# Kernel optimization log

Hardware: AMD Instinct MI355X
Metric: run time of the kernel (lower is better)

## Reference

```python
import math
import jax, jax.numpy as jnp
from jax import lax
import numpy as np

D_MODEL = 4096
BATCH = 2
SEQ = 8192
DEPTH = 1

ATTN_GROUPS = ((128, 1), (512, 4), (2048, 16))
N_GROUPS = 3
ATTN_HEAD_DIM = 128
ATTN_HEADS_PER_GROUP = D_MODEL // 512
ATTN_BLOCK = 128
ATTN_QKV_WIDTH = N_GROUPS * ATTN_HEADS_PER_GROUP * ATTN_HEAD_DIM
ATTN_OUT_WIDTH = ATTN_HEADS_PER_GROUP * ATTN_HEAD_DIM
MLSTM_HEADS = 8
MLSTM_QK_DIM = D_MODEL // 16
MLSTM_V_DIM = D_MODEL // 8
MLSTM_QK_WIDTH = MLSTM_HEADS * MLSTM_QK_DIM
MLSTM_V_WIDTH = MLSTM_HEADS * MLSTM_V_DIM
MLSTM_CHUNK = 64
GATE_SOFTCAP = 15.0
D_FF = 4 * D_MODEL
RMS_EPS = 1e-6
NEG = -1e30
IN_SPLITS = (ATTN_QKV_WIDTH, ATTN_QKV_WIDTH, ATTN_QKV_WIDTH,
             MLSTM_QK_WIDTH, MLSTM_QK_WIDTH, MLSTM_V_WIDTH, MLSTM_V_WIDTH,
             MLSTM_HEADS, MLSTM_HEADS)
IN_WIDTH = sum(IN_SPLITS)


def rms_norm(x, g):
    x32 = x.astype(jnp.float32)
    y = x32 * lax.rsqrt(jnp.mean(x32 * x32, axis=-1, keepdims=True) + RMS_EPS)
    return (y * g.astype(jnp.float32)).astype(x.dtype)


def _alibi_slope_list(n):
    def pow2(m):
        start = 2.0 ** (-(2.0 ** -(math.log2(m) - 3)))
        return [start ** (i + 1) for i in range(m)]
    if math.log2(n).is_integer():
        return pow2(n)
    c = 2 ** math.floor(math.log2(n))
    return pow2(c) + _alibi_slope_list(2 * c)[0::2][: n - c]


def attn_alibi_slopes():
    s = sorted(_alibi_slope_list(N_GROUPS * ATTN_HEADS_PER_GROUP), reverse=True)
    return np.asarray(s, dtype=np.float32).reshape(N_GROUPS, ATTN_HEADS_PER_GROUP)


def dilated_window_attention(q, k, v, window, dilation, slopes):
    B, S, H, E = q.shape
    d = dilation
    w = window // d
    L = S // d
    nb = -(-L // ATTN_BLOCK)
    Lp = nb * ATTN_BLOCK

    def strided_blocks(t):
        t = t.astype(jnp.float32).reshape(B, L, d, H, E).transpose(0, 3, 2, 1, 4)
        t = jnp.pad(t, ((0, 0), (0, 0), (0, 0), (0, Lp - L), (0, 0)))
        return t.reshape(B, H, d, nb, ATTN_BLOCK, E)

    def with_prev_block(t):
        prev = jnp.pad(t, ((0, 0), (0, 0), (0, 0), (1, 0), (0, 0), (0, 0)))[:, :, :, :-1]
        return jnp.concatenate([prev, t], axis=4)

    qb = strided_blocks(q)
    kk = with_prev_block(strided_blocks(k))
    vv = with_prev_block(strided_blocks(v))
    scores = jnp.einsum('bhrnqe,bhrnke->bhrnqk', qb, kk) * (E ** -0.5)
    qi = jnp.arange(ATTN_BLOCK)
    ki = jnp.arange(2 * ATTN_BLOCK) - ATTN_BLOCK
    rel = qi[:, None] - ki[None, :]
    key_pos = (jnp.arange(nb) * ATTN_BLOCK)[:, None] + ki[None, :]
    valid = ((rel >= 0) & (rel <= w))[None] & (key_pos >= 0)[:, None, :]
    bias = -slopes[:, None, None] * (rel * d).astype(jnp.float32)[None]
    scores = scores + bias[:, None, None]
    scores = jnp.where(valid, scores, NEG)
    lse = jax.nn.logsumexp(scores, axis=-1)
    p = jnp.exp(scores - lse[..., None])
    out = jnp.einsum('bhrnqk,bhrnke->bhrnqe', p, vv)
    out = out.reshape(B, H, d, Lp, E)[:, :, :, :L].transpose(0, 3, 2, 1, 4).reshape(B, S, H, E)
    lse = lse.reshape(B, H, d, Lp)[..., :L].transpose(0, 3, 2, 1).reshape(B, S, H)
    return out, lse


def mlstm_chunkwise(q, k, v, log_i, log_f):
    B, S, H, K = q.shape
    V = v.shape[-1]
    Lc = MLSTM_CHUNK
    NC = S // Lc

    def vec_chunks(t):
        return t.astype(jnp.float32).reshape(B, NC, Lc, H, t.shape[-1]).transpose(1, 0, 3, 2, 4)

    def gate_chunks(t):
        return t.astype(jnp.float32).reshape(B, NC, Lc, H).transpose(1, 0, 3, 2)

    causal = jnp.tril(jnp.ones((Lc, Lc), dtype=bool))

    def step(carry, xs):
        C, n, m = carry
        qc, kc, vc, lic, lfc = xs
        b = jnp.cumsum(lfc, axis=-1)
        Dm = jnp.where(causal, b[..., :, None] - b[..., None, :] + lic[..., None, :], NEG)
        inter = b + m[..., None]
        m_t = jnp.maximum(inter, jnp.max(Dm, axis=-1))
        w_intra = jnp.exp(Dm - m_t[..., None])
        w_inter = jnp.exp(inter - m_t)
        A = w_intra * jnp.einsum('bhte,bhse->bhts', qc, kc)
        num = (w_inter[..., None] * jnp.einsum('bhte,bhev->bhtv', qc, C)
               + jnp.einsum('bhts,bhsv->bhtv', A, vc))
        den = w_inter * jnp.einsum('bhte,bhe->bht', qc, n) + jnp.sum(A, axis=-1)
        h = num / jnp.maximum(jnp.abs(den), jnp.exp(-m_t))[..., None]
        g = b[..., -1:] - b + lic
        m_new = jnp.maximum(b[..., -1] + m, jnp.max(g, axis=-1))
        decay = jnp.exp(b[..., -1] + m - m_new)
        wk = jnp.exp(g - m_new[..., None])
        C = decay[..., None, None] * C + jnp.einsum('bhs,bhse,bhsv->bhev', wk, kc, vc)
        n = decay[..., None] * n + jnp.einsum('bhs,bhse->bhe', wk, kc)
        return (C, n, m_new), h

    init = (jnp.zeros((B, H, K, V), jnp.float32),
            jnp.zeros((B, H, K), jnp.float32),
            jnp.full((B, H), NEG, jnp.float32))
    xs = (vec_chunks(q), vec_chunks(k), vec_chunks(v), gate_chunks(log_i), gate_chunks(log_f))
    _, hs = lax.scan(step, init, xs)
    return hs.transpose(1, 0, 3, 2, 4).reshape(B, S, H, V)


def softcap(t):
    return GATE_SOFTCAP * jnp.tanh(t / GATE_SOFTCAP)


def setup_inputs(seed: int = 0) -> dict:
    key = jax.random.key(seed)
    ks = jax.random.split(key, 16)
    nrm = jax.random.normal
    f32 = jnp.float32
    return {
        'x': nrm(ks[0], (BATCH, SEQ, D_MODEL), f32),
        'norm_mix_g': 1.0 + 0.02 * nrm(ks[1], (DEPTH, D_MODEL), f32),
        'w_in': nrm(ks[2], (DEPTH, D_MODEL, IN_WIDTH), f32) * D_MODEL ** -0.5,
        'b_igate': 0.1 * nrm(ks[3], (DEPTH, MLSTM_HEADS), f32),
        'b_fgate': jnp.linspace(3.0, 6.0, MLSTM_HEADS, dtype=f32)[None] + 0.1 * nrm(ks[4], (DEPTH, MLSTM_HEADS), f32),
        'mlstm_norm_g': 1.0 + 0.02 * nrm(ks[5], (DEPTH, MLSTM_V_WIDTH), f32),
        'w_attn_branch': nrm(ks[6], (DEPTH, ATTN_OUT_WIDTH, D_MODEL), f32) * ATTN_OUT_WIDTH ** -0.5,
        'w_mlstm_branch': nrm(ks[7], (DEPTH, MLSTM_V_WIDTH, D_MODEL), f32) * MLSTM_V_WIDTH ** -0.5,
        'w_gate': nrm(ks[8], (DEPTH, D_MODEL, 2 * D_MODEL), f32) * D_MODEL ** -0.5,
        'b_gate': 0.02 * nrm(ks[9], (DEPTH, 2 * D_MODEL), f32),
        'w_out': nrm(ks[10], (DEPTH, D_MODEL, D_MODEL), f32) * D_MODEL ** -0.5,
        'norm_mlp_g': 1.0 + 0.02 * nrm(ks[11], (DEPTH, D_MODEL), f32),
        'w_up': nrm(ks[12], (DEPTH, D_MODEL, D_FF), f32) * D_MODEL ** -0.5,
        'w_down': nrm(ks[13], (DEPTH, D_FF, D_MODEL), f32) * D_FF ** -0.5,
        'norm_final_g': 1.0 + 0.02 * nrm(ks[14], (D_MODEL,), f32),
    }


def reference(x, norm_mix_g, w_in, b_igate, b_fgate, mlstm_norm_g, w_attn_branch,
              w_mlstm_branch, w_gate, b_gate, w_out, norm_mlp_g, w_up, w_down, norm_final_g):
    B, S, _ = x.shape
    slopes = jnp.asarray(attn_alibi_slopes())
    split_at = [int(c) for c in np.cumsum(IN_SPLITS)[:-1]]
    h = x
    for layer in range(DEPTH):
        xn = rms_norm(h, norm_mix_g[layer])
        proj = xn @ w_in[layer]
        a_q, a_k, a_v, m_q, m_k, m_v, m_o, m_i, m_f = jnp.split(proj, split_at, axis=-1)

        gshape = (B, S, N_GROUPS, ATTN_HEADS_PER_GROUP, ATTN_HEAD_DIM)
        a_q, a_k, a_v = a_q.reshape(gshape), a_k.reshape(gshape), a_v.reshape(gshape)
        outs, lses = [], []
        for g, (window, dilation) in enumerate(ATTN_GROUPS):
            o_g, lse_g = dilated_window_attention(a_q[:, :, g], a_k[:, :, g], a_v[:, :, g],
                                                  window, dilation, slopes[g])
            outs.append(o_g)
            lses.append(lse_g)
        outs = jnp.stack(outs, axis=2)
        mix_w = jax.nn.softmax(jnp.stack(lses, axis=2), axis=2)
        attn = jnp.sum(mix_w[..., None] * outs, axis=2).reshape(B, S, ATTN_OUT_WIDTH).astype(x.dtype)

        q = m_q.reshape(B, S, MLSTM_HEADS, MLSTM_QK_DIM)
        k = m_k.reshape(B, S, MLSTM_HEADS, MLSTM_QK_DIM) * (MLSTM_QK_DIM ** -0.5)
        v = m_v.reshape(B, S, MLSTM_HEADS, MLSTM_V_DIM)
        log_i = softcap((m_i + b_igate[layer]).astype(jnp.float32))
        log_f = jax.nn.log_sigmoid(softcap((m_f + b_fgate[layer]).astype(jnp.float32)))
        ht = mlstm_chunkwise(q, k, v, log_i, log_f)
        ht = ht * lax.rsqrt(jnp.mean(ht * ht, axis=-1, keepdims=True) + RMS_EPS)
        ht = ht * mlstm_norm_g[layer].astype(jnp.float32).reshape(MLSTM_HEADS, MLSTM_V_DIM)
        mlstm = (ht.reshape(B, S, MLSTM_V_WIDTH) * jax.nn.sigmoid(m_o.astype(jnp.float32))).astype(x.dtype)

        br_a = attn @ w_attn_branch[layer]
        br_m = mlstm @ w_mlstm_branch[layer]
        gates = jax.nn.sigmoid(xn @ w_gate[layer] + b_gate[layer])
        g_a, g_m = jnp.split(gates, 2, axis=-1)
        h = h + (g_a * br_a + g_m * br_m) @ w_out[layer]

        hn = rms_norm(h, norm_mlp_g[layer])
        u = jnp.square(jax.nn.relu(hn @ w_up[layer]))
        h = h + u @ w_down[layer]
    return rms_norm(h, norm_final_g)
```

## Files before the change

kernel.hip:

```cpp
#include <hip/hip_runtime.h>
#include <cstdio>
#include <cstdint>
#define PG8_NA8 32

namespace pg8 {
#define PG8_LAS __attribute__((address_space(3)))
typedef unsigned short bf16_t;
typedef short bf16x8 __attribute__((ext_vector_type(8)));
typedef int i32x4v __attribute__((ext_vector_type(4)));
typedef int i32x8v __attribute__((ext_vector_type(8)));
__device__ __forceinline__ i32x8v cat8(const bf16x8& a, const bf16x8& b) { return __builtin_shufflevector(__builtin_bit_cast(i32x4v, a), __builtin_bit_cast(i32x4v, b), 0, 1, 2, 3, 4, 5, 6, 7); }
typedef float f32x4 __attribute__((ext_vector_type(4)));
typedef unsigned u32x4 __attribute__((ext_vector_type(4)));
constexpr int BM = 256, BK = 64, HALF = 128, HTB = HALF * BK * 2  , STAGE_BYTES = 8 * HTB, NXCD = 8, WGM = 8;

__host__ __device__ __forceinline__ int lds_byte(int r, int c) { const int st = (r >> 4) * 2 + (c >> 5), rr = r & 15, cc = c & 31, ob = rr * 64 + cc * 2; return st * 1024 + (ob ^ (((ob >> 9) & 1) << 5)); }
__host__ __device__ __forceinline__ void stage_rc(int b, int& R, int& C) { const int st = b / 1024, sb = b % 1024, swz = sb ^ (((sb >> 9) & 1) << 5); R = (st >> 1) * 16 + swz / 64; C = (st & 1) * 32 + (swz % 64) / 2; }
__host__ __device__ __forceinline__ int perm32(int rho) { const int n = rho >> 4, i = rho & 15; return 8 * (i >> 2) + 4 * n + (i & 3); }

struct Unit { int pm, pn; };
struct Gemm { const bf16_t* A; const bf16_t* Bt; int M, N, K; const float* sa = nullptr; const float* sb = nullptr; };

struct StaticOrder {
    int nM, nN, nwg, G, c, wgm, skip_lo, skip_n;
// ... 465 lines not shown
constexpr int BATCH = 2, T = 8192, D = 4096, M = BATCH * T, FF = 16384;
constexpr int NCAT = 29952;
constexpr int W_IN_LD = 21520;
constexpr float RMS_EPS = 1e-6f;

constexpr size_t MiB = 1u << 20;
constexpr size_t WS_CTL = 0, CTL_ZERO_BYTES = 1 * MiB;
constexpr size_t WS_IFG = 1 * MiB, WS_LSE = 2 * MiB;
constexpr size_t WS_WATT = 8 * MiB, WS_WMLS = 16 * MiB, WS_WOUT = 48 * MiB, WS_WCAT = 80 * MiB, WS_XN = 314 * MiB;
constexpr size_t WS_QKV = 442 * MiB, WS_MQ = 730 * MiB, WS_MK = 794 * MiB, WS_MV = 858 * MiB, WS_MO = 986 * MiB;
constexpr size_t WS_AO = 80 * MiB, WS_HRAW = 176 * MiB, WS_ATT = 464 * MiB, WS_MLS = 496 * MiB, WS_WUP = 1114 * MiB, WS_WDOWN = 1242 * MiB;
constexpr size_t WS_XN8 = 1114 * MiB, WS_WG8 = WS_WCAT + (size_t)256 * (68 - PG8_NA8) * D * 2;
constexpr size_t WS_T1 = 794 * MiB, WS_MERGED = 80 * MiB, WS_HG = 848 * MiB, WS_U = 336 * MiB, WS_END = 1370 * MiB;
static_assert(WS_WCAT + (size_t)NCAT * D * 2 <= WS_XN && WS_XN + (size_t)M * D * 2 <= WS_QKV && WS_QKV + 3 * (size_t)M * 3072 * 2 <= WS_MQ, "ws map 1");
static_assert(WS_U + (size_t)M * FF * 2 <= WS_HG && WS_HG + (size_t)M * D * 2 <= WS_MO && WS_ATT >= WS_QKV && WS_ATT + (size_t)M * 1024 <= WS_MLS && WS_MLS + (size_t)M * D <= WS_MQ && WS_WDOWN + (size_t)D * FF * 2 <= WS_END && WS_MO + (size_t)M * D * 2 <= WS_WUP, "ws map 2");
constexpr int CW_TMO = 0, CW_CODE = 1, CW_BAR = 4096, CW_SS1 = 16384, CW_SA = 65536, CW_CMAX = 98304, CW_SB = 147456, CW_SAA = 196608, CW_SAM = 212992, CW_SAG = 229376, CW_XR = 245760;
static_assert(CW_XR + 16384 <= (int)(CTL_ZERO_BYTES / 4), "control region (XR)");
constexpr int CW_PAD_ = 0;
static_assert(CW_CMAX + 41984 <= CW_SB && CW_SB + 41984 <= CW_SAA && CW_SAG + 16384 <= (int)(CTL_ZERO_BYTES / 4), "control region");
constexpr int CW_UNUSED = 0;
constexpr int RING_OFF = 0, RING_BYTES = 131072;
constexpr int LDSCTL_OFF = 150528, MISC_OFF = LDSCTL_OFF + 320;
constexpr int LDS_BYTES = 155648;
static_assert(MISC_OFF + 128 <= LDS_BYTES, "LDS map");

#define GAS __attribute__((address_space(1)))
#define LAS __attribute__((address_space(3)))
typedef unsigned short bf16;
typedef unsigned v4u __attribute__((ext_vector_type(4)));
typedef unsigned v2u __attribute__((ext_vector_type(2)));
typedef float f32x4 __attribute__((ext_vector_type(4)));
typedef GAS unsigned gu32;
#define RLX_AGENT __ATOMIC_RELAXED, __HIP_MEMORY_SCOPE_AGENT
#define LDS_WAIT() asm volatile("s_waitcnt lgkmcnt(0)" ::: "memory")
// ... 80 lines not shown
    LAS unsigned char* lds; int tid, lane, wave, G, bx;
};
__device__ __forceinline__ float wave_sum(float v) {
#pragma unroll
    for (int o = 1; o < 64; o <<= 1) v += __shfl_xor(v, o);
    return v;
}
__device__ __forceinline__ float wave_max(float v) {
#pragma unroll
    for (int o = 1; o < 64; o <<= 1) v = fmaxf(v, __shfl_xor(v, o));
    return v;
}
template <int F8OUT = 0>
__device__ __forceinline__ void p0_transpose_item(const float* W, int K, int ld, int c0, int nblk, int ncols, bf16* WT, int row_off, LAS float* scr, int item, int lane, const float* kscale = nullptr, const unsigned* cmax = nullptr, float* sb_out = nullptr) {
    const int kb = item / nblk, nb = item % nblk, k0 = 64 * kb, n0 = 32 * nb;
    if ((lane & 31) < ncols) {
#pragma unroll 8
        for (int i = 0; i < 32; ++i) { const int kk = 2 * i + (lane >> 5); scr[kk * 33 + (lane & 31)] = W[(size_t)(k0 + kk) * ld + c0 + n0 + (lane & 31)]; }
    }
    LDS_WAIT(); asm volatile("" ::: "memory");
    const int c = lane & 7;
    f32x4 ks0 = {1.f, 1.f, 1.f, 1.f}, ks1 = ks0;
    if (kscale) { ks0 = *(const GAS f32x4*)(kscale + k0 + 8 * c); ks1 = *(const GAS f32x4*)(kscale + k0 + 8 * c + 4); }
#pragma unroll
    for (int j = 0; j < 4; ++j) { const int n = (lane >> 3) + 8 * j; const LAS float* s = scr + (8 * c) * 33 + n;
        if (F8OUT == 2) { if (n < ncols) { const float cm = __uint_as_float(cmax[row_off + n0 + n]), qs = cm > 0.f ? 127.0f / cm : 0.f;
            if (kb == 0 && c == 0) sb_out[row_off + n0 + n] = cm * (1.0f / 127.0f);
            unsigned lo = 0, hi = 0;
#pragma unroll
            for (int e = 0; e < 4; ++e) { lo |= ((unsigned)(int)__builtin_rintf(fminf(fmaxf(s[e * 33] * qs, -127.f), 127.f)) & 255u) << (8 * e); hi |= ((unsigned)(int)__builtin_rintf(fminf(fmaxf(s[(4 + e) * 33] * qs, -127.f), 127.f)) & 255u) << (8 * e); }
            *(GAS v2u*)((GAS unsigned char*)WT + (size_t)(row_off + n0 + n) * K + k0 + 8 * c) = (v2u){lo, hi}; } }
        else if (F8OUT == 1) { if (n < ncols) { int lo = 0, hi = 0;
            lo = __builtin_amdgcn_cvt_pk_fp8_f32(s[0 * 33] * 64.f, s[1 * 33] * 64.f, lo, false); lo = __builtin_amdgcn_cvt_pk_fp8_f32(s[2 * 33] * 64.f, s[3 * 33] * 64.f, lo, true);
            hi = __builtin_amdgcn_cvt_pk_fp8_f32(s[4 * 33] * 64.f, s[5 * 33] * 64.f, hi, false); hi = __builtin_amdgcn_cvt_pk_fp8_f32(s[6 * 33] * 64.f, s[7 * 33] * 64.f, hi, true);
            *(GAS v2u*)((GAS unsigned char*)WT + (size_t)(row_off + n0 + n) * K + k0 + 8 * c) = (v2u){(unsigned)lo, (unsigned)hi}; } }
        else if (n < ncols) {
            v4u o; o.x = pk2(s[0 * 33] * ks0.x, s[1 * 33] * ks0.y); o.y = pk2(s[2 * 33] * ks0.z, s[3 * 33] * ks0.w); o.z = pk2(s[4 * 33] * ks1.x, s[5 * 33] * ks1.y); o.w = pk2(s[6 * 33] * ks1.z, s[7 * 33] * ks1.w);
            *(GAS v4u*)(WT + (size_t)(row_off + n0 + n) * K + k0 + 8 * c) = o; } }
    LDS_WAIT(); asm volatile("" ::: "memory");
}
__device__ __forceinline__ void rms_row_to_bf16(const float* xrow, const float* g, bf16* orow, int lane, unsigned char* o8row = nullptr, float* sa_out = nullptr, float* inv_rstd = nullptr) {
    const GAS f32x4* xr = (const GAS f32x4*)xrow + lane; const GAS f32x4* gr = (const GAS f32x4*)g + lane;
    f32x4 v[16]; float s = 0.f;
#pragma unroll
    for (int j = 0; j < 16; ++j) { v[j] = xr[64 * j]; s += (v[j].x * v[j].x + v[j].y * v[j].y) + (v[j].z * v[j].z + v[j].w * v[j].w); }
    const float rt = sqrtf(wave_sum(s) * (1.f / D) + RMS_EPS), rstd = 1.f / rt;
    if (inv_rstd && lane == 0) *inv_rstd = rt;
    GAS v2u* o8 = (GAS v2u*)orow + lane;
    float ymax = 0.f;
#pragma unroll
    for (int j = 0; j < 16; ++j) { const f32x4 gg = gr[64 * j]; v[j].x *= rstd * gg.x; v[j].y *= rstd * gg.y; v[j].z *= rstd * gg.z; v[j].w *= rstd * gg.w;
        v2u w; w.x = pk2(v[j].x, v[j].y); w.y = pk2(v[j].z, v[j].w); o8[64 * j] = w;
        ymax = fmaxf(ymax, fmaxf(fmaxf(fabsf(v[j].x), fabsf(v[j].y)), fmaxf(fabsf(v[j].z), fabsf(v[j].w)))); }
    if (o8row) { ymax = wave_max(ymax); const float qs = ymax > 0.f ? 127.0f / ymax : 0.f;
        if (lane == 0) *sa_out = ymax * (1.0f / 127.0f);
#pragma unroll
        for (int j = 0; j < 16; ++j) { const unsigned q = ((unsigned)(int)__builtin_rintf(fminf(fmaxf(v[j].x * qs, -127.f), 127.f)) & 255u) | (((unsigned)(int)__builtin_rintf(fminf(fmaxf(v[j].y * qs, -127.f), 127.f)) & 255u) << 8) | (((unsigned)(int)__builtin_rintf(fminf(fmaxf(v[j].z * qs, -127.f), 127.f)) & 255u) << 16) | (((unsigned)(int)__builtin_rintf(fminf(fmaxf(v[j].w * qs, -127.f), 127.f)) & 255u) << 24);
            ((GAS unsigned*)o8row)[lane + 64 * j] = q; } }
}
struct P0Args { const float *x, *g_mix, *w_in, *w_attn, *w_mlstm, *w_gate, *w_out; bf16 *WCAT, *WATT, *WMLS, *WOUT, *XN; float* SS; unsigned char *XNQ, *WQ; float* SA; unsigned* CMAX; float* SB; float* XR; };
__device__ __forceinline__ void p0_pass_a(const Ctx& F, const P0Args& A) {
    const int gw = F.bx * NWAVES + F.wave, NGW = F.G * NWAVES, lane = F.lane;
    for (int it = gw; it < 116 * 16 + 64 + 256 + 256; it += NGW) {
        const float* W; int ld, c0, k0, co;
        if (it < 116 * 16) { const int cc = it % 116, kc = it / 116; W = cc < 84 ? A.w_in : A.w_gate; ld = cc < 84 ? W_IN_LD : 8192; c0 = cc < 84 ? 256 * cc : 256 * (cc - 84); k0 = 256 * kc; co = 256 * cc; }
        else if (it < 116 * 16 + 64) { const int r = it - 116 * 16; W = A.w_attn; ld = D; c0 = 256 * (r & 15); k0 = 256 * (r >> 4); co = 29696 + c0; }
        else if (it < 116 * 16 + 64 + 256) { const int r = it - 116 * 16 - 64; W = A.w_mlstm; ld = D; c0 = 256 * (r & 15); k0 = 256 * (r >> 4); co = 33792 + c0; }
        else { const int r = it - 116 * 16 - 64 - 256; W = A.w_out; ld = D; c0 = 256 * (r & 15); k0 = 256 * (r >> 4); co = 37888 + c0; }
        const GAS f32x4* p = (const GAS f32x4*)(W + (size_t)k0 * ld + c0) + lane;
        f32x4 mx = {0.f, 0.f, 0.f, 0.f};
#pragma unroll 16
        for (int k = 0; k < 256; ++k) { const f32x4 v = *(const GAS f32x4*)((const GAS float*)p + (size_t)k * ld);
            mx.x = fmaxf(mx.x, fabsf(v.x)); mx.y = fmaxf(mx.y, fabsf(v.y)); mx.z = fmaxf(mx.z, fabsf(v.z)); mx.w = fmaxf(mx.w, fabsf(v.w)); }
        unsigned* cm = A.CMAX + co + 4 * lane;
        atomicMax(cm + 0, __float_as_uint(mx.x)); atomicMax(cm + 1, __float_as_uint(mx.y)); atomicMax(cm + 2, __float_as_uint(mx.z)); atomicMax(cm + 3, __float_as_uint(mx.w));
    }
    { GAS v4u* z = (GAS v4u*)(A.WCAT + (size_t)29712 * D); const int gt = F.bx * (NWAVES * 64) + F.tid, NT = F.G * NWAVES * 64;
      for (int i = gt; i < 240 * D / 8; i += NT) z[i] = (v4u){0u, 0u, 0u, 0u}; }
    for (int m = gw; m < M; m += NGW) rms_row_to_bf16(A.x + (size_t)m * D, A.g_mix, A.XN + (size_t)m * D, lane, A.XNQ + (size_t)m * D, A.SA + m, A.XR + m);
    { const int gt = F.bx * (NWAVES * 64) + F.tid, NT = F.G * NWAVES * 64; for (int i = gt; i < 2 * M; i += NT) A.SS[i] = 0.f; }
}
__device__ __forceinline__ void p0_prologue(const Ctx& F, const P0Args& A) {
    LAS float* scr = (LAS float*)(F.lds + RING_OFF + F.wave * 16384);
    const int gw = F.bx * NWAVES + F.wave, NGW = F.G * NWAVES;
    constexpr int I_IN = 64 * 672, I_GATE = 64 * 256, I_IF = 64, I_ATT = 16 * 128, I_MLS = 64 * 128, I_OUT = 64 * 128, I_MQK = 64 * 128;
    constexpr int NITEMS = I_IN + I_GATE + I_IF + I_ATT + I_MLS + I_OUT + I_MQK;
    for (int it = gw; it < NITEMS; it += NGW) {
// ... 57 lines not shown
            float a0 = 0.f, a1 = 0.f;
            for (int rel = 0; rel < nk; ++rel) {
                const float p = rel < 64 ? __shfl(p0, rel) : (rel < 128 ? __shfl(p1, rel - 64) : __shfl(p2, 0));
                const unsigned vv = ((const GAS unsigned*)(Vs + (size_t)(j - rel) * 128))[lane];
                a0 += p * bflo(vv); a1 += p * bfhi(vv);
            }
            const float inv = 1.0f / sum;
            const size_t m = (size_t)b * T + r + (size_t)d * j;
            ((GAS unsigned*)(AO + (size_t)g * pg8::ATT_G + m * 1024 + h * 128))[lane] = pk2(a0 * inv, a1 * inv);
            if (lane == 0) LSE[((size_t)g * M + m) * 8 + h] = mx + __logf(sum);
        }
    }
}
constexpr int AV_PITCH = 272;
constexpr int AV_WAVE_BYTES = 32 * AV_PITCH;
__device__ __forceinline__ void attn_fast(const Ctx& F, const bf16* QKV, bf16* AO, float* LSE, const float* w_up, const float* w_down, bf16* WUP, bf16* WDOWN, const float* g_mlp, int wg_rank, int wg_count) {
    const int gw = wg_rank * NWAVES + F.wave, NGW = wg_count * NWAVES, lane = F.lane, c = lane & 31, hi = lane >> 5;
    LAS unsigned char* vimg = F.lds + RING_OFF + F.wave * AV_WAVE_BYTES;
    LAS float* tscr = (LAS float*)(F.lds + RING_OFF + NWAVES * AV_WAVE_BYTES + F.wave * 8448);
    static_assert(NWAVES * (AV_WAVE_BYTES + 8448) <= LDSCTL_OFF, "per-wave V images + copy tiles inside the phase scratch");
    const int trb = (4 * hi + ((lane & 15) >> 2)) * AV_PITCH + ((lane >> 4) & 1) * 32 + (lane & 3) * 8;
    const int strow = lane >> 4, stcol = (lane & 15) * 16;
    for (int it = gw; it < 3 * 2 * 8 * 256; it += NGW) {
        const int g = it / 4096, rem = it % 4096, b = rem / 2048, rem2 = rem % 2048, h = rem2 / 256, ck = rem2 % 256;
        const int sh = 2 * g, d = 1 << sh, L = 8192 >> sh, pos0 = ck * 32, r = pos0 / L, q0 = pos0 % L;
        const size_t seq = (size_t)g * pg8::ATT_G + (((size_t)(b * 8 + h) << 13) + (size_t)r * L) * 128;
        const bf16* Qs = QKV + seq; const bf16* Ks = QKV + pg8::ATT_T + seq; const bf16* Vs = QKV + 2 * pg8::ATT_T + seq;
        const float sdl = alibi_slope(g, h) * (float)d * 1.4426950408889634f, scl = 0.08838834764831845f * 1.4426950408889634f;
        const int kb_lo = q0 >= 128 ? 0 : (128 - q0) >> 5;
        const int kbase = q0 - 128;
        bf16x8v qf[8];
// ... 64 lines not shown
        }
        const float inv = 1.0f / lsum;
        const size_t m = (size_t)b * T + r + (size_t)d * (q0 + c);
        bf16* orow = AO + (size_t)g * pg8::ATT_G + m * 1024 + h * 128;
#pragma unroll
        for (int db = 0; db < 4; ++db)
#pragma unroll
            for (int kp = 0; kp < 2; ++kp) {
                unsigned ax = pg8::cvt_pk_bf16(o[db][8 * kp] * inv, o[db][8 * kp + 1] * inv), ay = pg8::cvt_pk_bf16(o[db][8 * kp + 2] * inv, o[db][8 * kp + 3] * inv);
                unsigned bx = pg8::cvt_pk_bf16(o[db][8 * kp + 4] * inv, o[db][8 * kp + 5] * inv), by = pg8::cvt_pk_bf16(o[db][8 * kp + 6] * inv, o[db][8 * kp + 7] * inv);
                { const auto r = __builtin_amdgcn_permlane32_swap(ax, bx, false, false); ax = r[0]; bx = r[1]; }
                { const auto r = __builtin_amdgcn_permlane32_swap(ay, by, false, false); ay = r[0]; by = r[1]; }
                *(GAS v4u*)(orow + 32 * db + 16 * kp + 8 * hi) = (v4u){ax, ay, bx, by}; }
        if (hi == 0) LSE[((size_t)g * M + m) * 8 + h] = (mx + __builtin_amdgcn_logf(lsum)) * 0.6931471805599453f;
        for (int ci = (it * 16) / 3; ci < ((it + 1) * 16) / 3; ++ci) {
            if (ci < 64 * 512) p0_transpose_item(w_up, D, FF, 0, 512, 32, WUP, 0, tscr, ci, lane, g_mlp);
            else p0_transpose_item(w_down, FF, D, 0, 128, 32, WDOWN, 0, tscr, ci - 64 * 512, lane);
        }
    }
}
__device__ __forceinline__ float softcap15(float x) { return 15.0f * tanhf(x * (1.0f / 15.0f)); }
__device__ __forceinline__ void mlstm_naive(const Ctx& F, const bf16* MQ, const bf16* MK, const bf16* MV, const float* IFG, const float* b_i, const float* b_f, bf16* HRAW) {
    LAS bf16* qs = (LAS bf16*)(F.lds + RING_OFF); LAS bf16* ks = qs + 64 * 256; LAS bf16* vs = ks + 64 * 256;
    LAS float* gi = (LAS float*)(vs + 64 * 32); LAS float* gf = gi + 64; LAS float* red = gf + 64; LAS float* rden = red + 1024;
    const int tid = F.tid, j = tid & 31, eg = tid >> 5;
    for (int item = F.bx; item < 256; item += F.G) {
        const int b = item >> 7, h = (item >> 4) & 7, vsl = item & 15;
        float C[16], n[16];
#pragma unroll
        for (int e = 0; e < 16; ++e) { C[e] = 0.f; n[e] = 0.f; }
        const float bi = b_i[h], bfv = b_f[h];
// ... 285 lines not shown
#pragma unroll
        for (int j = 0; j < 8; ++j) rmax = fmaxf(rmax, fmaxf(fmaxf(fmaxf(fabsf(bflo(w[j].x)), fabsf(bfhi(w[j].x))), fmaxf(fabsf(bflo(w[j].y)), fabsf(bfhi(w[j].y)))), fmaxf(fmaxf(fabsf(bflo(w[j].z)), fabsf(bfhi(w[j].z))), fmaxf(fabsf(bflo(w[j].w)), fabsf(bfhi(w[j].w))))));
        rmax = wave_max(rmax); const float qs = rmax > 0.f ? 127.0f / rmax : 0.f;
        if (lane == 0) SAo[m] = rmax * (1.0f / 127.0f);
#pragma unroll
        for (int j = 0; j < 8; ++j) { const float v[8] = {bflo(w[j].x), bfhi(w[j].x), bflo(w[j].y), bfhi(w[j].y), bflo(w[j].z), bfhi(w[j].z), bflo(w[j].w), bfhi(w[j].w)};
            *(GAS v2u*)(XQ + (size_t)m * 4096 + (lane + 64 * j) * 8) = q8x8(v, qs); }
    }
}
__device__ __forceinline__ void p6_rmsnorm(const Ctx& F, const float* h, const float* g, bf16* HN) {
    const int gw = F.bx * NWAVES + F.wave, NGW = F.G * NWAVES;
    for (int m = gw; m < M; m += NGW) rms_row_to_bf16(h + (size_t)m * D, g, HN + (size_t)m * D, F.lane);
}
__device__ __forceinline__ void p9_final(const Ctx& F, const bf16* H2, const float* SS, const float* g, float* out) {
    const size_t gt = (size_t)F.bx * (NWAVES * 64) + F.tid, NT = (size_t)F.G * NWAVES * 64;
    for (size_t i = gt; i < (size_t)M * D / 4; i += 2 * NT) {
        const size_t i2 = i + NT;
        const bool two = i2 < (size_t)M * D / 4;
        const v2u ha = *(const GAS v2u*)(H2 + i * 4); const v2u hb = two ? *(const GAS v2u*)(H2 + i2 * 4) : (v2u){0u, 0u};
        { const size_t m = i >> 10; const int c4 = (int)(i & 1023) * 4; const float rstd = 1.f / sqrtf(SS[m] * (1.f / D) + RMS_EPS); const f32x4 gg = *(const GAS f32x4*)(g + c4);
          f32x4 o; o.x = bflo(ha.x) * rstd * gg.x; o.y = bfhi(ha.x) * rstd * gg.y; o.z = bflo(ha.y) * rstd * gg.z; o.w = bfhi(ha.y) * rstd * gg.w; *(GAS f32x4*)(out + i * 4) = o; }
        if (two) { const size_t m = i2 >> 10; const int c4 = (int)(i2 & 1023) * 4; const float rstd = 1.f / sqrtf(SS[m] * (1.f / D) + RMS_EPS); const f32x4 gg = *(const GAS f32x4*)(g + c4);
          f32x4 o; o.x = bflo(hb.x) * rstd * gg.x; o.y = bfhi(hb.x) * rstd * gg.y; o.z = bflo(hb.y) * rstd * gg.z; o.w = bfhi(hb.y) * rstd * gg.w; *(GAS f32x4*)(out + i2 * 4) = o; }
    }
}

struct Args { const float* in[15]; float* out; unsigned char* ws; int ph_lo, ph_hi, li, pad; };
__global__ void __launch_bounds__(NWAVES * 64, 2) hybrid_fwd(Args args) {
    extern __shared__ __attribute__((aligned(16))) unsigned char lds[];
    Ctx F;
    F.lds = (LAS unsigned char*)lds;
    volatile LAS unsigned* MISC = (volatile LAS unsigned*)(F.lds + MISC_OFF);
    F.tid = threadIdx.x; F.lane = F.tid & 63; F.wave = __builtin_amdgcn_readfirstlane(F.tid >> 6);
    F.G = gridDim.x; F.bx = blockIdx.x;
    unsigned char* ws = args.ws;
    gu32* ctl = (gu32*)(ws + WS_CTL);
    const float* x = args.in[0]; const float* g_mix = args.in[1]; const float* w_in = args.in[2]; const float* b_ig = args.in[3]; const float* b_fg = args.in[4];
    const float* g_mls = args.in[5]; const float* w_attn = args.in[6]; const float* w_mlstm = args.in[7]; const float* w_gate = args.in[8]; const float* b_gate = args.in[9];
    const float* w_out = args.in[10]; const float* g_mlp = args.in[11]; const float* w_up = args.in[12]; const float* w_down = args.in[13]; const float* g_fin = args.in[14];
    float* out = args.out;
    bf16* WCAT = (bf16*)(ws + WS_WCAT); bf16* WATT = (bf16*)(ws + WS_WATT); bf16* WMLS = (bf16*)(ws + WS_WMLS); bf16* WOUT = (bf16*)(ws + WS_WOUT);
    bf16* WUP = (bf16*)(ws + WS_WUP); bf16* WDOWN = (bf16*)(ws + WS_WDOWN); bf16* XN = (bf16*)(ws + WS_XN);
    unsigned char* XNQ = ws + WS_XN8; unsigned char* WQ = ws + WS_WCAT;
    unsigned char* ATTQ = ws + WS_ATT; unsigned char* MLSQ = ws + WS_MLS; unsigned char* MERGEDQ = ws + WS_MLS;
    float* SAA = (float*)(ws + WS_CTL) + CW_SAA; float* SAM = (float*)(ws + WS_CTL) + CW_SAM; float* SAG = (float*)(ws + WS_CTL) + CW_SAG;
    float* XR = (float*)(ws + WS_CTL) + CW_XR;
    float* SA = (float*)(ws + WS_CTL) + CW_SA; unsigned* CMAX = (unsigned*)(ws + WS_CTL) + CW_CMAX; float* SB = (float*)(ws + WS_CTL) + CW_SB;
    bf16* QKV = (bf16*)(ws + WS_QKV); bf16* MQ = (bf16*)(ws + WS_MQ); bf16* MK = (bf16*)(ws + WS_MK); bf16* MV = (bf16*)(ws + WS_MV); bf16* MO = (bf16*)(ws + WS_MO);
    float* IFG = (float*)(ws + WS_IFG); float* LSE = (float*)(ws + WS_LSE); bf16* GATES = (bf16*)out;
    bf16* AO = (bf16*)(ws + WS_AO); bf16* HRAW = (bf16*)(ws + WS_HRAW); bf16* ATT = (bf16*)(ws + WS_ATT); bf16* MLS = (bf16*)(ws + WS_MLS);
    bf16* T1 = (bf16*)(ws + WS_T1); float* SS1 = (float*)(ws + WS_CTL) + CW_SS1; float* SS2 = SS1 + M; bf16* MERGED = (bf16*)(ws + WS_MERGED); bf16* HG = (bf16*)(ws + WS_HG); bf16* U = (bf16*)(ws + WS_U);

    for (int u = F.tid; u < (LDS_BYTES - LDSCTL_OFF) / 4; u += NWAVES * 64) ((LAS unsigned*)(F.lds + LDSCTL_OFF))[u] = 0u;
    __syncthreads();
    XcdBarrier bar; bar.bar = (unsigned*)(ctl + CW_BAR); bar.x = 0; bar.st = nullptr;
    if (N_LAUNCHES != PER_PHASE) bar = xcd_barrier_post((unsigned*)(ctl + CW_BAR), MISC + 8);
#define GRID_BAR(seam) do { if (N_LAUNCHES == PER_PHASE) { if (F.tid == 0) __hip_atomic_store(ctl + CW_TMO, 0xBADBA0u | (unsigned)(seam), RLX_AGENT); } else { xcd_barrier(bar); } } while (0)
    const int lo = args.ph_lo, hi = args.ph_hi;
#if defined(MK_LAST_PHASE)
    if (lo > MK_LAST_PHASE) return;
#endif
#define IN(k) (lo <= (k) && (k) < hi)
#define BOTH(k) (IN(k) && IN((k) + 1))

    if (IN(0)) { const P0Args A{x, g_mix, w_in, w_attn, w_mlstm, w_gate, w_out, WCAT, WATT, WMLS, WOUT, XN, SS1, XNQ, WQ, SA, CMAX, SB, XR};
        p0_pass_a(F, A); GRID_BAR(0); p0_prologue(F, A);
#if MK_DUP == 0
        GRID_BAR(0); p0_prologue(F, A);
#endif
        if (BOTH(0)) GRID_BAR(0); }
    if (IN(1)) {
        pg8::Gemm g{(const pg8::bf16_t*)XNQ, (const pg8::bf16_t*)WQ, M, NCAT - 256 - 4096, D / 2, SA, SB}; pg8::StaticOrder S; S.init(M, NCAT - 256 - 4096, F.G, F.bx, 8, 36, 16);
        pg8::EpiInProj E{QKV, ws, GATES, b_gate, 0, 1.0f};
        {
          pg8::Gemm gb{XN, WCAT + (size_t)14848 * D, M, 4096, D}; pg8::StaticOrder Sb; Sb.init(M, 4096, F.G, F.bx); pg8::EpiInProj Eb{QKV, ws, GATES, b_gate, 36, 1.0f};
          pg8::gemm_phase<pg8::EpiInProj, pg8::StaticOrder, PG8_ALIGN, PG8_SP2>(F.lds + RING_OFF, gb, Sb, Eb); }
        static_assert(pg8::EpiInProj::MQ_OFF == WS_MQ && pg8::EpiInProj::MK_OFF == WS_MK && pg8::EpiInProj::MV_OFF == WS_MV && pg8::EpiInProj::MO_OFF == WS_MO, "epilogue offsets vs ws map");
        pg8::gemm_phase<pg8::EpiInProj, pg8::StaticOrder, PG8_ALIGN, PG8_SP2, 2>(F.lds + RING_OFF, g, S, E);
        { Ctx F2 = F; asm volatile("" : "+v"(F2.lane), "+v"(F2.tid));
          p1_if_gates(F2, XN, WCAT + (size_t)(NCAT - 256) * D, IFG); }
        if (BOTH(1)) GRID_BAR(1);
    }
    if (IN(2)) {
        if (F.G >= 2) {
            const int half = F.G >> 1, odd_n = F.G - half;
            if ((F.bx & 1) == 0 && (F.bx >> 1) < half) { mlstm_fast(F, MQ, MK, MV, IFG, b_ig, b_fg, HRAW, F.bx >> 1, half);
#if MK_DUP == 21
                __syncthreads(); mlstm_fast(F, MQ, MK, MV, IFG, b_ig, b_fg, HRAW, F.bx >> 1, half);
#endif
            } else { attn_fast(F, QKV, AO, LSE, w_up, w_down, WUP, WDOWN, g_mlp, (F.bx & 1) ? (F.bx >> 1) : (odd_n - 1), odd_n);
#if MK_DUP == 20
                attn_fast(F, QKV, AO, LSE, w_up, w_down, WUP, WDOWN, g_mlp, (F.bx & 1) ? (F.bx >> 1) : (odd_n - 1), odd_n);
#endif
            }
        } else { attn_fast(F, QKV, AO, LSE, w_up, w_down, WUP, WDOWN, g_mlp, 0, 1); __syncthreads(); mlstm_fast(F, MQ, MK, MV, IFG, b_ig, b_fg, HRAW, 0, 1); }
        if (BOTH(2)) GRID_BAR(2);
    }
    if (IN(3)) { const P3Args A{AO, LSE, HRAW, MO, g_mls, ATTQ, MLSQ, SAA, SAM}; p3_mix(F, A);
#if MK_DUP == 3
        GRID_BAR(3); p3_mix(F, A);
#endif
        if (BOTH(3)) GRID_BAR(3); }
    if (IN(4)) {
        const pg8::Gemm ga{(const pg8::bf16_t*)ATTQ, (const pg8::bf16_t*)WATT, M, D, 512, SAA, SB + 29696};
        const pg8::Gemm gm{(const pg8::bf16_t*)MLSQ, (const pg8::bf16_t*)WMLS, M, D, 2048, SAM, SB + 33792};
        pg8::StaticOrder S; S.init(M, D, F.G, F.bx);
        if ((F.bx & 1) == 0) {
        { pg8::EpiBranchA E{T1}; pg8::gemm_phase<pg8::EpiBranchA, pg8::StaticOrder, PG8_ALIGN, PG8_SP2, 2>(F.lds + RING_OFF, ga, S, E); }
        VM_WAIT();
        { pg8::EpiBranchM E{T1, GATES, MERGED}; pg8::gemm_phase<pg8::EpiBranchM, pg8::StaticOrder, PG8_ALIGN, PG8_SP2, 2>(F.lds + RING_OFF, gm, S, E); }
        } else {
        { pg8::EpiBranchM1 E{T1, GATES}; pg8::gemm_phase<pg8::EpiBranchM1, pg8::StaticOrder, PG8_ALIGN, PG8_SP2, 2>(F.lds + RING_OFF, gm, S, E); }
        VM_WAIT();
        { pg8::EpiBranchA2 E{T1, GATES, MERGED}; pg8::gemm_phase<pg8::EpiBranchA2, pg8::StaticOrder, PG8_ALIGN, PG8_SP2, 2>(F.lds + RING_OFF, ga, S, E); }
        }
        GRID_BAR(4);
        p45_quant_rows(F, MERGED, MERGEDQ, SAG);
        if (BOTH(4)) GRID_BAR(4);
    }
    if (IN(5)) {
        pg8::Gemm g{(const pg8::bf16_t*)MERGEDQ, (const pg8::bf16_t*)WOUT, M, D, 2048, SAG, SB + 37888}; pg8::StaticOrder S; S.init(M, D, F.G, F.bx); pg8::EpiOutProj E{XN, XR, g_mix, HG, SS1};
        pg8::gemm_phase<pg8::EpiOutProj, pg8::StaticOrder, PG8_ALIGN, PG8_SP2, 2>(F.lds + RING_OFF, g, S, E);
        if (BOTH(5)) GRID_BAR(5);
    }
    if (IN(7)) {
        pg8::Gemm g{HG, WUP, M, FF, D}; pg8::StaticOrder S; S.init(M, FF, F.G, F.bx); pg8::EpiUp E{U, SS1};
        pg8::gemm_phase<pg8::EpiUp, pg8::StaticOrder, PG8_ALIGN, PG8_SP2>(F.lds + RING_OFF, g, S, E);
#if MK_DUP == 7
        GRID_BAR(7); pg8::gemm_phase<pg8::EpiUp, pg8::StaticOrder, PG8_ALIGN, PG8_SP2>(F.lds + RING_OFF, g, S, E);
#endif
        if (BOTH(7)) GRID_BAR(7);
    }
    if (IN(8)) {
        pg8::Gemm g{U, WDOWN, M, D, FF}; pg8::StaticOrder S; S.init(M, D, F.G, F.bx, 4); pg8::EpiDown E{HG, SS2};
        pg8::gemm_phase<pg8::EpiDown, pg8::StaticOrder, PG8_ALIGN, PG8_SP2>(F.lds + RING_OFF, g, S, E);
        if (BOTH(8)) GRID_BAR(8);
    }
    if (IN(9)) p9_final(F, HG, SS2, g_fin, out);
#undef IN
#undef BOTH
}

extern "C" void kernel_launch(void* const* d_in, const int* in_sizes, int n_in, void* d_out, int out_size, void* d_ws, size_t ws_size, hipStream_t stream) {
    static int grid = 0;
    if (grid == 0) {
// ... 22 lines not shown
```

Before: 7.286 ms.

## Quantize MLP up-projection to int8 with per-row and per-column scales

Moves the w_up GEMM from bf16 to the int8 path. The code computes per-column abs-max of g_mlp-scaled w_up in pass A, quantizes the w_up transpose to int8 inside the attention phase, and adds a grid barrier plus a per-row quantization of HG after the out-projection. The up GEMM then runs on quantized operands with scale vectors, and the scale arrays move to a separate workspace region. The intent is to cut the cost of the largest GEMM through higher int8 throughput and half the operand bytes, at the price of an extra barrier, a quantization pass and lower precision. The final RMS-norm loop is also widened to 8 elements per thread.

```diff
diff --git a/kernel.hip b/kernel.hip
--- a/kernel.hip
+++ b/kernel.hip
@@ -503,10 +503,12 @@
 constexpr size_t WS_T1 = 794 * MiB, WS_MERGED = 80 * MiB, WS_HG = 848 * MiB, WS_U = 336 * MiB, WS_END = 1370 * MiB;
 static_assert(WS_WCAT + (size_t)NCAT * D * 2 <= WS_XN && WS_XN + (size_t)M * D * 2 <= WS_QKV && WS_QKV + 3 * (size_t)M * 3072 * 2 <= WS_MQ, "ws map 1");
 static_assert(WS_U + (size_t)M * FF * 2 <= WS_HG && WS_HG + (size_t)M * D * 2 <= WS_MO && WS_ATT >= WS_QKV && WS_ATT + (size_t)M * 1024 <= WS_MLS && WS_MLS + (size_t)M * D <= WS_MQ && WS_WDOWN + (size_t)D * FF * 2 <= WS_END && WS_MO + (size_t)M * D * 2 <= WS_WUP, "ws map 2");
-constexpr int CW_TMO = 0, CW_CODE = 1, CW_BAR = 4096, CW_SS1 = 16384, CW_SA = 65536, CW_CMAX = 98304, CW_SB = 147456, CW_SAA = 196608, CW_SAM = 212992, CW_SAG = 229376, CW_XR = 245760;
-static_assert(CW_XR + 16384 <= (int)(CTL_ZERO_BYTES / 4), "control region (XR)");
+constexpr int CW_TMO = 0, CW_CODE = 1, CW_BAR = 4096, CW_SS1 = 16384, CW_CMAX = 98304;
+constexpr int NUP8 = 64;
+constexpr size_t WS_SCL = 4 * MiB;
+constexpr int SCL_SB = 0, SCL_SA = 65536, SCL_SAA = SCL_SA + 16384, SCL_SAM = SCL_SAA + 16384, SCL_SAG = SCL_SAM + 16384, SCL_SAH = SCL_SAG + 16384, SCL_XR = SCL_SAH + 16384;
+static_assert(CW_CMAX + 58368 <= (int)(CTL_ZERO_BYTES / 4) && 58368 <= SCL_SA && WS_SCL + (size_t)(SCL_XR + 16384) * 4 <= 8 * MiB, "control / scale regions");
 constexpr int CW_PAD_ = 0;
-static_assert(CW_CMAX + 41984 <= CW_SB && CW_SB + 41984 <= CW_SAA && CW_SAG + 16384 <= (int)(CTL_ZERO_BYTES / 4), "control region");
 constexpr int CW_UNUSED = 0;
 constexpr int RING_OFF = 0, RING_BYTES = 131072;
 constexpr int LDSCTL_OFF = 150528, MISC_OFF = LDSCTL_OFF + 320;
@@ -617,21 +619,25 @@
 template <int F8OUT = 0>
 __device__ __forceinline__ void p0_transpose_item(const float* W, int K, int ld, int c0, int nblk, int ncols, bf16* WT, int row_off, LAS float* scr, int item, int lane, const float* kscale = nullptr, const unsigned* cmax = nullptr, float* sb_out = nullptr) {
     const int kb = item / nblk, nb = item % nblk, k0 = 64 * kb, n0 = 32 * nb;
+    const int c = lane & 7;
+    unsigned cmv[4] = {0u, 0u, 0u, 0u};
+    if (F8OUT == 2) {
+#pragma unroll
+        for (int j = 0; j < 4; ++j) { const int n = (lane >> 3) + 8 * j; if (n < ncols) cmv[j] = cmax[row_off + n0 + n]; } }
+    f32x4 ks0 = {1.f, 1.f, 1.f, 1.f}, ks1 = ks0;
+    if (kscale) { ks0 = *(const GAS f32x4*)(kscale + k0 + 8 * c); ks1 = *(const GAS f32x4*)(kscale + k0 + 8 * c + 4); }
     if ((lane & 31) < ncols) {
 #pragma unroll 8
         for (int i = 0; i < 32; ++i) { const int kk = 2 * i + (lane >> 5); scr[kk * 33 + (lane & 31)] = W[(size_t)(k0 + kk) * ld + c0 + n0 + (lane & 31)]; }
     }
     LDS_WAIT(); asm volatile("" ::: "memory");
-    const int c = lane & 7;
-    f32x4 ks0 = {1.f, 1.f, 1.f, 1.f}, ks1 = ks0;
-    if (kscale) { ks0 = *(const GAS f32x4*)(kscale + k0 + 8 * c); ks1 = *(const GAS f32x4*)(kscale + k0 + 8 * c + 4); }
 #pragma unroll
     for (int j = 0; j < 4; ++j) { const int n = (lane >> 3) + 8 * j; const LAS float* s = scr + (8 * c) * 33 + n;
-        if (F8OUT == 2) { if (n < ncols) { const float cm = __uint_as_float(cmax[row_off + n0 + n]), qs = cm > 0.f ? 127.0f / cm : 0.f;
+        if (F8OUT == 2) { if (n < ncols) { const float cm = __uint_as_float(cmv[j]), qs = cm > 0.f ? 127.0f / cm : 0.f;
             if (kb == 0 && c == 0) sb_out[row_off + n0 + n] = cm * (1.0f / 127.0f);
             unsigned lo = 0, hi = 0;
 #pragma unroll
-            for (int e = 0; e < 4; ++e) { lo |= ((unsigned)(int)__builtin_rintf(fminf(fmaxf(s[e * 33] * qs, -127.f), 127.f)) & 255u) << (8 * e); hi |= ((unsigned)(int)__builtin_rintf(fminf(fmaxf(s[(4 + e) * 33] * qs, -127.f), 127.f)) & 255u) << (8 * e); }
+            for (int e = 0; e < 4; ++e) { lo |= ((unsigned)(int)__builtin_rintf(fminf(fmaxf(s[e * 33] * ks0[e] * qs, -127.f), 127.f)) & 255u) << (8 * e); hi |= ((unsigned)(int)__builtin_rintf(fminf(fmaxf(s[(4 + e) * 33] * ks1[e] * qs, -127.f), 127.f)) & 255u) << (8 * e); }
             *(GAS v2u*)((GAS unsigned char*)WT + (size_t)(row_off + n0 + n) * K + k0 + 8 * c) = (v2u){lo, hi}; } }
         else if (F8OUT == 1) { if (n < ncols) { int lo = 0, hi = 0;
             lo = __builtin_amdgcn_cvt_pk_fp8_f32(s[0 * 33] * 64.f, s[1 * 33] * 64.f, lo, false); lo = __builtin_amdgcn_cvt_pk_fp8_f32(s[2 * 33] * 64.f, s[3 * 33] * 64.f, lo, true);
@@ -661,19 +667,20 @@
         for (int j = 0; j < 16; ++j) { const unsigned q = ((unsigned)(int)__builtin_rintf(fminf(fmaxf(v[j].x * qs, -127.f), 127.f)) & 255u) | (((unsigned)(int)__builtin_rintf(fminf(fmaxf(v[j].y * qs, -127.f), 127.f)) & 255u) << 8) | (((unsigned)(int)__builtin_rintf(fminf(fmaxf(v[j].z * qs, -127.f), 127.f)) & 255u) << 16) | (((unsigned)(int)__builtin_rintf(fminf(fmaxf(v[j].w * qs, -127.f), 127.f)) & 255u) << 24);
             ((GAS unsigned*)o8row)[lane + 64 * j] = q; } }
 }
-struct P0Args { const float *x, *g_mix, *w_in, *w_attn, *w_mlstm, *w_gate, *w_out; bf16 *WCAT, *WATT, *WMLS, *WOUT, *XN; float* SS; unsigned char *XNQ, *WQ; float* SA; unsigned* CMAX; float* SB; float* XR; };
+struct P0Args { const float *x, *g_mix, *w_in, *w_attn, *w_mlstm, *w_gate, *w_out, *w_up, *g_mlp; bf16 *WCAT, *WATT, *WMLS, *WOUT, *XN; float* SS; unsigned char *XNQ, *WQ; float* SA; unsigned* CMAX; float* SB; float* XR; };
 __device__ __forceinline__ void p0_pass_a(const Ctx& F, const P0Args& A) {
     const int gw = F.bx * NWAVES + F.wave, NGW = F.G * NWAVES, lane = F.lane;
-    for (int it = gw; it < 116 * 16 + 64 + 256 + 256; it += NGW) {
-        const float* W; int ld, c0, k0, co;
+    for (int it = gw; it < 116 * 16 + 64 + 256 + 256 + NUP8 * 16; it += NGW) {
+        const float* W; int ld, c0, k0, co; const float* ksc = nullptr;
         if (it < 116 * 16) { const int cc = it % 116, kc = it / 116; W = cc < 84 ? A.w_in : A.w_gate; ld = cc < 84 ? W_IN_LD : 8192; c0 = cc < 84 ? 256 * cc : 256 * (cc - 84); k0 = 256 * kc; co = 256 * cc; }
         else if (it < 116 * 16 + 64) { const int r = it - 116 * 16; W = A.w_attn; ld = D; c0 = 256 * (r & 15); k0 = 256 * (r >> 4); co = 29696 + c0; }
         else if (it < 116 * 16 + 64 + 256) { const int r = it - 116 * 16 - 64; W = A.w_mlstm; ld = D; c0 = 256 * (r & 15); k0 = 256 * (r >> 4); co = 33792 + c0; }
-        else { const int r = it - 116 * 16 - 64 - 256; W = A.w_out; ld = D; c0 = 256 * (r & 15); k0 = 256 * (r >> 4); co = 37888 + c0; }
+        else if (it < 116 * 16 + 64 + 256 + 256) { const int r = it - 116 * 16 - 64 - 256; W = A.w_out; ld = D; c0 = 256 * (r & 15); k0 = 256 * (r >> 4); co = 37888 + c0; }
+        else { const int r = it - 116 * 16 - 64 - 256 - 256; W = A.w_up; ld = FF; c0 = 256 * (r % NUP8); k0 = 256 * (r / NUP8); co = 41984 + c0; ksc = A.g_mlp + k0; }
         const GAS f32x4* p = (const GAS f32x4*)(W + (size_t)k0 * ld + c0) + lane;
         f32x4 mx = {0.f, 0.f, 0.f, 0.f};
 #pragma unroll 16
-        for (int k = 0; k < 256; ++k) { const f32x4 v = *(const GAS f32x4*)((const GAS float*)p + (size_t)k * ld);
+        for (int k = 0; k < 256; ++k) { f32x4 v = *(const GAS f32x4*)((const GAS float*)p + (size_t)k * ld); if (ksc) v *= ksc[k];
             mx.x = fmaxf(mx.x, fabsf(v.x)); mx.y = fmaxf(mx.y, fabsf(v.y)); mx.z = fmaxf(mx.z, fabsf(v.z)); mx.w = fmaxf(mx.w, fabsf(v.w)); }
         unsigned* cm = A.CMAX + co + 4 * lane;
         atomicMax(cm + 0, __float_as_uint(mx.x)); atomicMax(cm + 1, __float_as_uint(mx.y)); atomicMax(cm + 2, __float_as_uint(mx.z)); atomicMax(cm + 3, __float_as_uint(mx.w));
@@ -761,7 +768,7 @@
 }
 constexpr int AV_PITCH = 272;
 constexpr int AV_WAVE_BYTES = 32 * AV_PITCH;
-__device__ __forceinline__ void attn_fast(const Ctx& F, const bf16* QKV, bf16* AO, float* LSE, const float* w_up, const float* w_down, bf16* WUP, bf16* WDOWN, const float* g_mlp, int wg_rank, int wg_count) {
+__device__ __forceinline__ void attn_fast(const Ctx& F, const bf16* QKV, bf16* AO, float* LSE, const float* w_up, const float* w_down, bf16* WUP, bf16* WDOWN, const float* g_mlp, const unsigned* cmax_up, float* sb_up, int wg_rank, int wg_count) {
     const int gw = wg_rank * NWAVES + F.wave, NGW = wg_count * NWAVES, lane = F.lane, c = lane & 31, hi = lane >> 5;
     LAS unsigned char* vimg = F.lds + RING_OFF + F.wave * AV_WAVE_BYTES;
     LAS float* tscr = (LAS float*)(F.lds + RING_OFF + NWAVES * AV_WAVE_BYTES + F.wave * 8448);
@@ -856,7 +863,8 @@
                 *(GAS v4u*)(orow + 32 * db + 16 * kp + 8 * hi) = (v4u){ax, ay, bx, by}; }
         if (hi == 0) LSE[((size_t)g * M + m) * 8 + h] = (mx + __builtin_amdgcn_logf(lsum)) * 0.6931471805599453f;
         for (int ci = (it * 16) / 3; ci < ((it + 1) * 16) / 3; ++ci) {
-            if (ci < 64 * 512) p0_transpose_item(w_up, D, FF, 0, 512, 32, WUP, 0, tscr, ci, lane, g_mlp);
+            if (ci < 64 * 512) { if ((ci & 511) < 8 * NUP8) p0_transpose_item<2>(w_up, D, FF, 0, 512, 32, WUP, 0, tscr, ci, lane, g_mlp, cmax_up, sb_up);
+                                 else p0_transpose_item(w_up, D, FF, 0, 512, 32, WUP, 0, tscr, ci, lane, g_mlp); }
             else p0_transpose_item(w_down, FF, D, 0, 128, 32, WDOWN, 0, tscr, ci - 64 * 512, lane);
         }
     }
@@ -1172,14 +1180,15 @@
 }
 __device__ __forceinline__ void p9_final(const Ctx& F, const bf16* H2, const float* SS, const float* g, float* out) {
     const size_t gt = (size_t)F.bx * (NWAVES * 64) + F.tid, NT = (size_t)F.G * NWAVES * 64;
-    for (size_t i = gt; i < (size_t)M * D / 4; i += 2 * NT) {
-        const size_t i2 = i + NT;
-        const bool two = i2 < (size_t)M * D / 4;
-        const v2u ha = *(const GAS v2u*)(H2 + i * 4); const v2u hb = two ? *(const GAS v2u*)(H2 + i2 * 4) : (v2u){0u, 0u};
-        { const size_t m = i >> 10; const int c4 = (int)(i & 1023) * 4; const float rstd = 1.f / sqrtf(SS[m] * (1.f / D) + RMS_EPS); const f32x4 gg = *(const GAS f32x4*)(g + c4);
-          f32x4 o; o.x = bflo(ha.x) * rstd * gg.x; o.y = bfhi(ha.x) * rstd * gg.y; o.z = bflo(ha.y) * rstd * gg.z; o.w = bfhi(ha.y) * rstd * gg.w; *(GAS f32x4*)(out + i * 4) = o; }
-        if (two) { const size_t m = i2 >> 10; const int c4 = (int)(i2 & 1023) * 4; const float rstd = 1.f / sqrtf(SS[m] * (1.f / D) + RMS_EPS); const f32x4 gg = *(const GAS f32x4*)(g + c4);
-          f32x4 o; o.x = bflo(hb.x) * rstd * gg.x; o.y = bfhi(hb.x) * rstd * gg.y; o.z = bflo(hb.y) * rstd * gg.z; o.w = bfhi(hb.y) * rstd * gg.w; *(GAS f32x4*)(out + i2 * 4) = o; }
+    for (size_t i = gt; i < (size_t)M * D / 8; i += NT) {
+        const size_t m = i >> 9; const int c8 = (int)(i & 511) * 8;
+        const v4u hw = *(const GAS v4u*)(H2 + i * 8);
+        const float rstd = 1.f / sqrtf(SS[m] * (1.f / D) + RMS_EPS);
+        const f32x4 g0 = *(const GAS f32x4*)(g + c8), g1 = *(const GAS f32x4*)(g + c8 + 4);
+        f32x4 o0, o1;
+        o0.x = bflo(hw.x) * rstd * g0.x; o0.y = bfhi(hw.x) * rstd * g0.y; o0.z = bflo(hw.y) * rstd * g0.z; o0.w = bfhi(hw.y) * rstd * g0.w;
+        o1.x = bflo(hw.z) * rstd * g1.x; o1.y = bfhi(hw.z) * rstd * g1.y; o1.z = bflo(hw.w) * rstd * g1.z; o1.w = bfhi(hw.w) * rstd * g1.w;
+        *(GAS f32x4*)(out + i * 8) = o0; *(GAS f32x4*)(out + i * 8 + 4) = o1;
     }
 }
 
@@ -1201,9 +1210,9 @@
     bf16* WUP = (bf16*)(ws + WS_WUP); bf16* WDOWN = (bf16*)(ws + WS_WDOWN); bf16* XN = (bf16*)(ws + WS_XN);
     unsigned char* XNQ = ws + WS_XN8; unsigned char* WQ = ws + WS_WCAT;
     unsigned char* ATTQ = ws + WS_ATT; unsigned char* MLSQ = ws + WS_MLS; unsigned char* MERGEDQ = ws + WS_MLS;
-    float* SAA = (float*)(ws + WS_CTL) + CW_SAA; float* SAM = (float*)(ws + WS_CTL) + CW_SAM; float* SAG = (float*)(ws + WS_CTL) + CW_SAG;
-    float* XR = (float*)(ws + WS_CTL) + CW_XR;
-    float* SA = (float*)(ws + WS_CTL) + CW_SA; unsigned* CMAX = (unsigned*)(ws + WS_CTL) + CW_CMAX; float* SB = (float*)(ws + WS_CTL) + CW_SB;
+    float* SCL = (float*)(ws + WS_SCL); float* SAA = SCL + SCL_SAA; float* SAM = SCL + SCL_SAM; float* SAG = SCL + SCL_SAG; float* SAH = SCL + SCL_SAH; float* XR = SCL + SCL_XR;
+    float* SA = SCL + SCL_SA; unsigned* CMAX = (unsigned*)(ws + WS_CTL) + CW_CMAX; float* SB = SCL + SCL_SB;
+    unsigned char* H1Q = ws + WS_MERGED;
     bf16* QKV = (bf16*)(ws + WS_QKV); bf16* MQ = (bf16*)(ws + WS_MQ); bf16* MK = (bf16*)(ws + WS_MK); bf16* MV = (bf16*)(ws + WS_MV); bf16* MO = (bf16*)(ws + WS_MO);
     float* IFG = (float*)(ws + WS_IFG); float* LSE = (float*)(ws + WS_LSE); bf16* GATES = (bf16*)out;
     bf16* AO = (bf16*)(ws + WS_AO); bf16* HRAW = (bf16*)(ws + WS_HRAW); bf16* ATT = (bf16*)(ws + WS_ATT); bf16* MLS = (bf16*)(ws + WS_MLS);
@@ -1221,7 +1230,7 @@
 #define IN(k) (lo <= (k) && (k) < hi)
 #define BOTH(k) (IN(k) && IN((k) + 1))
 
-    if (IN(0)) { const P0Args A{x, g_mix, w_in, w_attn, w_mlstm, w_gate, w_out, WCAT, WATT, WMLS, WOUT, XN, SS1, XNQ, WQ, SA, CMAX, SB, XR};
+    if (IN(0)) { const P0Args A{x, g_mix, w_in, w_attn, w_mlstm, w_gate, w_out, w_up, g_mlp, WCAT, WATT, WMLS, WOUT, XN, SS1, XNQ, WQ, SA, CMAX, SB, XR};
         p0_pass_a(F, A); GRID_BAR(0); p0_prologue(F, A);
 #if MK_DUP == 0
         GRID_BAR(0); p0_prologue(F, A);
@@ -1246,12 +1255,12 @@
 #if MK_DUP == 21
                 __syncthreads(); mlstm_fast(F, MQ, MK, MV, IFG, b_ig, b_fg, HRAW, F.bx >> 1, half);
 #endif
-            } else { attn_fast(F, QKV, AO, LSE, w_up, w_down, WUP, WDOWN, g_mlp, (F.bx & 1) ? (F.bx >> 1) : (odd_n - 1), odd_n);
+            } else { attn_fast(F, QKV, AO, LSE, w_up, w_down, WUP, WDOWN, g_mlp, CMAX + 41984, SB + 41984, (F.bx & 1) ? (F.bx >> 1) : (odd_n - 1), odd_n);
 #if MK_DUP == 20
-                attn_fast(F, QKV, AO, LSE, w_up, w_down, WUP, WDOWN, g_mlp, (F.bx & 1) ? (F.bx >> 1) : (odd_n - 1), odd_n);
+                attn_fast(F, QKV, AO, LSE, w_up, w_down, WUP, WDOWN, g_mlp, CMAX + 41984, SB + 41984, (F.bx & 1) ? (F.bx >> 1) : (odd_n - 1), odd_n);
 #endif
             }
-        } else { attn_fast(F, QKV, AO, LSE, w_up, w_down, WUP, WDOWN, g_mlp, 0, 1); __syncthreads(); mlstm_fast(F, MQ, MK, MV, IFG, b_ig, b_fg, HRAW, 0, 1); }
+        } else { attn_fast(F, QKV, AO, LSE, w_up, w_down, WUP, WDOWN, g_mlp, CMAX + 41984, SB + 41984, 0, 1); __syncthreads(); mlstm_fast(F, MQ, MK, MV, IFG, b_ig, b_fg, HRAW, 0, 1); }
         if (BOTH(2)) GRID_BAR(2);
     }
     if (IN(3)) { const P3Args A{AO, LSE, HRAW, MO, g_mls, ATTQ, MLSQ, SAA, SAM}; p3_mix(F, A);
@@ -1279,14 +1288,16 @@
     if (IN(5)) {
         pg8::Gemm g{(const pg8::bf16_t*)MERGEDQ, (const pg8::bf16_t*)WOUT, M, D, 2048, SAG, SB + 37888}; pg8::StaticOrder S; S.init(M, D, F.G, F.bx); pg8::EpiOutProj E{XN, XR, g_mix, HG, SS1};
         pg8::gemm_phase<pg8::EpiOutProj, pg8::StaticOrder, PG8_ALIGN, PG8_SP2, 2>(F.lds + RING_OFF, g, S, E);
+        GRID_BAR(5);
+        p45_quant_rows(F, HG, H1Q, SAH);
         if (BOTH(5)) GRID_BAR(5);
     }
     if (IN(7)) {
-        pg8::Gemm g{HG, WUP, M, FF, D}; pg8::StaticOrder S; S.init(M, FF, F.G, F.bx); pg8::EpiUp E{U, SS1};
-        pg8::gemm_phase<pg8::EpiUp, pg8::StaticOrder, PG8_ALIGN, PG8_SP2>(F.lds + RING_OFF, g, S, E);
-#if MK_DUP == 7
-        GRID_BAR(7); pg8::gemm_phase<pg8::EpiUp, pg8::StaticOrder, PG8_ALIGN, PG8_SP2>(F.lds + RING_OFF, g, S, E);
-#endif
+        pg8::EpiUp E{U, SS1};
+        { pg8::Gemm g{(const pg8::bf16_t*)H1Q, (const pg8::bf16_t*)WUP, M, 256 * NUP8, 2048, SAH, SB + 41984}; pg8::StaticOrder S; S.init(M, 256 * NUP8, F.G, F.bx);
+          pg8::gemm_phase<pg8::EpiUp, pg8::StaticOrder, PG8_ALIGN, PG8_SP2, 2>(F.lds + RING_OFF, g, S, E); }
+        if (NUP8 < 64) { pg8::Gemm g{HG, WUP, M, 256 * (64 - NUP8), D}; pg8::StaticOrder S; S.init(M, 256 * (64 - NUP8), F.G, F.bx, 8, 0, NUP8);
+          pg8::gemm_phase<pg8::EpiUp, pg8::StaticOrder, PG8_ALIGN, PG8_SP2>(F.lds + RING_OFF, g, S, E); }
         if (BOTH(7)) GRID_BAR(7);
     }
     if (IN(8)) {
```

Result: faster. 6.605 ms (-9.3%).
